# Kernel tuning notes

Hardware: AMD Instinct MI355X
Metric: run time of the kernel (lower is better)

Reference implementation:

```python
import math
import jax
import jax.numpy as jnp
from jax import lax

D_MODEL = 1024
BATCH = 4
SEQ = 4096
DEPTH = 4
DEC_BATCH = 2
DEC_SEQ = 16384

N_EVEN = (DEPTH + 1) // 2
N_ODD = DEPTH // 2
MIX_WIDTH = D_MODEL
S5_WIDTH = D_MODEL // 2
S5_GROUP = 16
S5_GROUPS = S5_WIDTH // S5_GROUP
S5_STATE = 64
RW_WIDTH = D_MODEL // 2
RW_HEAD = 64
RW_HEADS = RW_WIDTH // RW_HEAD
RW_LORA = 32
RW_DECAY_SCALE = math.exp(-0.5)
RW_GN_EPS = 64e-5
EVEN_IN = 2 * S5_WIDTH + 4 * RW_WIDTH + 2 * RW_LORA
EVEN_SPLITS = (S5_WIDTH, 2 * S5_WIDTH, 2 * S5_WIDTH + RW_WIDTH, 2 * S5_WIDTH + 2 * RW_WIDTH, 2 * S5_WIDTH + 3 * RW_WIDTH, 2 * S5_WIDTH + 4 * RW_WIDTH, 2 * S5_WIDTH + 4 * RW_WIDTH + RW_LORA)
HY_WIDTH = D_MODEL
HY_ORDER = 2
HY_BANDS = 16
HY_EMB = 1 + 2 * HY_BANDS
HY_HIDDEN = 64
HY_FAST_DECAY = 0.3
HY_SLOW_DECAY = 1.5
HY_DECAY_TARGET = 1e-2
LN_EPS = 1e-5
DN_ALPHA = (2 * DEPTH) ** 0.25
DN_BETA = (8 * DEPTH) ** -0.25


def layer_norm(x, g, b):
    xf = x.astype(jnp.float32)
    mean = jnp.mean(xf, -1, keepdims=True)
    var = jnp.mean(jnp.square(xf - mean), -1, keepdims=True)
    y = (xf - mean) * lax.rsqrt(var + LN_EPS) * g.astype(jnp.float32) + b.astype(jnp.float32)
    return y.astype(x.dtype)


def token_shift(x, mu):
    xp = jnp.pad(x, ((0, 0), (1, 1), (0, 0)))
    return x + mu * (0.5 * (xp[:, :-2] + xp[:, 2:]) - x)


def short_conv3(x, w, b):
    xp = jnp.pad(x, ((0, 0), (1, 1), (0, 0)))
    return xp[:, :-2] * w[0] + xp[:, 1:-1] * w[1] + xp[:, 2:] * w[2] + b


def diagonal_linear_scan(lam_bar, drive):
    decay = jnp.broadcast_to(lam_bar, (drive.shape[0], 1) + lam_bar.shape)

    def combine(left, right):
        a_l, b_l = left
        a_r, b_r = right
        return a_l * a_r, a_r * b_l + b_r

    _, states = lax.associative_scan(combine, (decay, drive), axis=0)
    return states


def s5_branch(u, p, i):
    f32 = jnp.float32
    bsz, L, _ = u.shape
    uf = u.astype(f32)
    b_mat = lax.complex(p["s5_b_re"][i].astype(f32), p["s5_b_im"][i].astype(f32))
    ug = uf.reshape(bsz, L, S5_GROUPS, S5_GROUP).astype(jnp.complex64)
    bu = jnp.einsum("blgp,gnp->lbgn", ug, b_mat)
    y = uf * p["s5_d"][i].astype(f32)
    for d in range(2):
        lam = lax.complex(p["s5_lambda_re"][i][d].astype(f32), p["s5_lambda_im"][i][d].astype(f32))
        dt = jnp.exp(p["s5_log_step"][i][d].astype(f32))[:, None]
        lam_bar = jnp.exp(lam * dt)
        drive = bu * ((lam_bar - 1.0) / lam)
        if d == 1:
            drive = jnp.flip(drive, 0)
        states = diagonal_linear_scan(lam_bar, drive)
        if d == 1:
            states = jnp.flip(states, 0)
        c_mat = lax.complex(p["s5_c_re"][i][d].astype(f32), p["s5_c_im"][i][d].astype(f32))
        y = y + jnp.einsum("lbgn,gpn->blgp", states, c_mat).real.reshape(bsz, L, S5_WIDTH)
    y = jax.nn.gelu(y)
    return y * jax.nn.sigmoid(y @ p["s5_glu_w"][i].astype(f32) + p["s5_glu_b"][i].astype(f32))


def rwkv7_scan(r, w, k, v, kk, b):
    bsz, L, H, N = r.shape

    def step(S, inp):
        r_t, w_t, k_t, v_t, kk_t, b_t = inp
        sa = jnp.einsum("bhvk,bhk->bhv", S, -kk_t)
        S = S * w_t[:, :, None, :] + sa[..., None] * b_t[:, :, None, :] + v_t[..., None] * k_t[:, :, None, :]
        y = jnp.einsum("bhvk,bhk->bhv", S, r_t)
        return S, y

    S0 = jnp.zeros((bsz, H, N, N), jnp.float32)
    xs = (jnp.moveaxis(r, 1, 0), jnp.moveaxis(w, 1, 0), jnp.moveaxis(k, 1, 0),
          jnp.moveaxis(v, 1, 0), jnp.moveaxis(kk, 1, 0), jnp.moveaxis(b, 1, 0))
    _, ys = lax.scan(step, S0, xs)
    return jnp.moveaxis(ys, 0, 1)


def rwkv7_branch(r, k, v, wd, ad, p, i):
    f32 = jnp.float32
    bsz, L, _ = r.shape
    hs = (bsz, L, RW_HEADS, RW_HEAD)
    mu = p["rw_mu_rkv"][i].astype(f32)
    mu_l = p["rw_mu_lora"][i].astype(f32)
    r = token_shift(r.astype(f32), mu[0])
    k = token_shift(k.astype(f32), mu[1])
    v = token_shift(v.astype(f32), mu[2])
    wt = jnp.tanh(token_shift(wd.astype(f32), mu_l[0]))
    at = token_shift(ad.astype(f32), mu_l[1])
    kk = (k * p["rw_k_k"][i].astype(f32)).reshape(hs)
    kk = kk / jnp.maximum(jnp.sqrt(jnp.sum(kk * kk, -1, keepdims=True)), 1e-12)
    rh = r.reshape(hs)
    vh = v.reshape(hs)
    k_a = p["rw_k_a"][i].astype(f32)
    outs = []
    for d in range(2):
        decay = jnp.exp(-RW_DECAY_SCALE * jax.nn.sigmoid(p["rw_w0"][i][d].astype(f32) + wt @ p["rw_w_up"][i][d].astype(f32)))
        a = jax.nn.sigmoid(p["rw_a0"][i][d].astype(f32) + at @ p["rw_a_up"][i].astype(f32))
        k_d = (k * (1.0 + (a - 1.0) * k_a)).reshape(hs)
        b_d = kk * a.reshape(hs)
        seq = (rh, decay.reshape(hs), k_d, vh, kk, b_d)
        if d == 1:
            seq = tuple(jnp.flip(t, 1) for t in seq)
        y_d = rwkv7_scan(*seq)
        outs.append(jnp.flip(y_d, 1) if d == 1 else y_d)
    y = outs[0] + outs[1]
    mean = jnp.mean(y, -1, keepdims=True)
    var = jnp.mean(jnp.square(y - mean), -1, keepdims=True)
    y = ((y - mean) * lax.rsqrt(var + RW_GN_EPS)).reshape(bsz, L, RW_WIDTH)
    y = y * p["rw_lnx_w"][i].astype(f32) + p["rw_lnx_b"][i].astype(f32)
    bonus = jnp.sum(rh * k.reshape(hs) * p["rw_r_k"][i].astype(f32), -1, keepdims=True) * vh
    return y + bonus.reshape(bsz, L, RW_WIDTH)


def even_mixer(x, p, i):
    f32 = jnp.float32
    proj = x @ p["ev_w_in"][i]
    u_a, z_a, r, k, v, z_b, wd, ad = jnp.split(proj, EVEN_SPLITS, axis=-1)
    y_a = s5_branch(u_a, p, i) * jax.nn.silu(z_a.astype(f32))
    y_b = rwkv7_branch(r, k, v, wd, ad, p, i) * jax.nn.silu(z_b.astype(f32))
    y = jnp.concatenate([y_a, y_b], axis=-1).astype(x.dtype)
    return y @ p["ev_w_out"][i]


def hyena_filters(L, p, i):
    f32 = jnp.float32
    t = jnp.linspace(0.0, 1.0, L, dtype=f32)[:, None]
    w = 2.0 * math.pi * jnp.arange(L, dtype=f32)[:, None] / L
    f = jnp.linspace(1e-4, HY_BANDS - 1, HY_BANDS, dtype=f32)[None, :]
    z = jnp.concatenate([t, jnp.cos(f * w), -jnp.sin(f * w)], axis=-1)
    freq = p["hy_f_freq"][i].astype(f32)
    h = jnp.sin(freq * (z @ p["hy_f_w1"][i].astype(f32) + p["hy_f_b1"][i].astype(f32)))
    h = jnp.sin(freq * (h @ p["hy_f_w2"][i].astype(f32) + p["hy_f_b2"][i].astype(f32)))
    h = (h @ p["hy_f_w3"][i].astype(f32)).reshape(L, 2, HY_ORDER, HY_WIDTH)
    deltas = jnp.abs(jnp.linspace(math.log(HY_DECAY_TARGET) / HY_SLOW_DECAY, math.log(HY_DECAY_TARGET) / HY_FAST_DECAY, HY_WIDTH, dtype=f32))
    h = h * jnp.exp(-t * deltas)[:, None, None, :]
    h = h * lax.rsqrt(jnp.sum(h * h, axis=(0, 1), keepdims=True))
    g = jnp.concatenate([h[:, 0], jnp.zeros((1, HY_ORDER, HY_WIDTH), f32), jnp.flip(h[1:, 1], 0)], axis=0)
    return jnp.fft.rfft(g, axis=0)


def hyena_mixer(x, p, i):
    f32 = jnp.float32
    bsz, L, _ = x.shape
    proj = x @ p["hy_w_in"][i]
    streams = short_conv3(proj[..., :3 * HY_WIDTH].astype(f32), p["hy_short_w"][i].astype(f32), p["hy_short_b"][i].astype(f32))
    v, x1, x2 = jnp.split(streams, 3, axis=-1)
    gate = proj[..., 3 * HY_WIDTH:].astype(f32)
    g_hat = hyena_filters(L, p, i)
    f_bias = p["hy_f_bias"][i].astype(f32)
    z = v
    for o, x_o in enumerate((x1, x2)):
        zc = jnp.fft.irfft(jnp.fft.rfft(z, n=2 * L, axis=1) * g_hat[:, o], n=2 * L, axis=1)[:, :L]
        z = x_o * (zc + z * f_bias[o])
    y = (z * jax.nn.silu(gate)).astype(x.dtype)
    return y @ p["hy_w_out"][i]


def encoder_trunk(x, p):
    for layer in range(DEPTH):
        i = layer // 2
        if layer % 2 == 0:
            f = even_mixer(x, p, i)
        else:
            f = hyena_mixer(x, p, i)
        x = layer_norm(DN_ALPHA * x + f, p["ln_g"][layer], p["ln_b"][layer])
    return x


def setup_inputs(seed: int = 0) -> dict:
    key = jax.random.key(seed)
    ks = iter(jax.random.split(key, 40))
    f32 = jnp.float32

    def nrm(shape, scale):
        return scale * jax.random.normal(next(ks), shape, f32)

    def unif(shape, lo, hi):
        return jax.random.uniform(next(ks), shape, f32, minval=lo, maxval=hi)

    NE, NO, G, N, P = N_EVEN, N_ODD, S5_GROUPS, S5_STATE, S5_GROUP
    return {
        "x_prompt": nrm((BATCH, SEQ, D_MODEL), 1.0),
        "x_sample": nrm((DEC_BATCH, DEC_SEQ, D_MODEL), 1.0),
        "ev_w_in": nrm((NE, D_MODEL, EVEN_IN), D_MODEL ** -0.5),
        "ev_w_out": nrm((NE, MIX_WIDTH, D_MODEL), DN_BETA * MIX_WIDTH ** -0.5),
        "s5_lambda_re": -0.5 * (1.0 + nrm((NE, 2, G, N), 0.02)),
        "s5_lambda_im": math.pi * jnp.arange(N, dtype=f32) + nrm((NE, 2, G, N), 0.01),
        "s5_log_step": unif((NE, 2, G), math.log(1e-3), math.log(1e-1)),
        "s5_b_re": nrm((NE, G, N, P), (2 * P) ** -0.5),
        "s5_b_im": nrm((NE, G, N, P), (2 * P) ** -0.5),
        "s5_c_re": nrm((NE, 2, G, P, N), (2 * N) ** -0.5),
        "s5_c_im": nrm((NE, 2, G, P, N), (2 * N) ** -0.5),
        "s5_d": nrm((NE, S5_WIDTH), 1.0),
        "s5_glu_w": nrm((NE, S5_WIDTH, S5_WIDTH), S5_WIDTH ** -0.5),
        "s5_glu_b": nrm((NE, S5_WIDTH), 0.01),
        "rw_mu_rkv": unif((NE, 3, RW_WIDTH), 0.0, 1.0),
        "rw_mu_lora": unif((NE, 2, RW_LORA), 0.0, 1.0),
        "rw_w0": jnp.linspace(-4.0, 2.0, RW_WIDTH, dtype=f32) + nrm((NE, 2, RW_WIDTH), 0.1),
        "rw_w_up": nrm((NE, 2, RW_LORA, RW_WIDTH), 0.1 * RW_LORA ** -0.5),
        "rw_a0": nrm((NE, 2, RW_WIDTH), 0.1),
        "rw_a_up": nrm((NE, RW_LORA, RW_WIDTH), 0.1 * RW_LORA ** -0.5),
        "rw_k_k": 0.85 + nrm((NE, RW_WIDTH), 0.02),
        "rw_k_a": 1.0 + nrm((NE, RW_WIDTH), 0.02),
# ... rest of the reference not shown
```

## Files before the change

### kernel.hip

```cpp
#include <hip/hip_runtime.h>
#include <hip/hip_cooperative_groups.h>
#include <cstdio>
#include <cstdint>
namespace cg = cooperative_groups;

#ifndef ONE_LAUNCH
#define ONE_LAUNCH 1
#endif

#define DEVI __device__ __forceinline__
constexpr int NT = 512;
constexpr int T = 49152;
constexpr int TPROMPT = 16384;
constexpr int LDS_BYTES = 133120;
constexpr int NPH_EVEN = 11, NPH_ODD = 6;
constexpr int NPHASES = 2 * (NPH_EVEN + NPH_ODD);

typedef __attribute__((ext_vector_type(8))) short bf16x8;
typedef __attribute__((ext_vector_type(4))) float f32x4;
typedef unsigned short ushort_t;
typedef float f32x2 __attribute__((ext_vector_type(2)));

struct Params { const float* in[38]; float* out; unsigned char* ws; int ph_lo; int ph_hi; };

// ... 187 lines not shown
#undef PG8_LDB
#undef PG8_MMA
#undef PG8_WAIT_V
#undef PG8_WAIT_L
#undef PG8_BAR
#undef PG8_SCHED
}

struct EpiEvenIn {
  static constexpr bool PERM = true, TRANS = true;
  ushort_t* ps5; ushort_t* prw;
  DEVI void operator()(const f32x4 (&acc)[2][2][4][2], const Unit& u, int wr, int wc, int fr, int fq) const {
#pragma unroll
    for (int ai = 0; ai < 2; ++ai)
#pragma unroll
      for (int m = 0; m < 4; ++m) {
        const size_t row = (size_t)u.pm * BM + ai * HALF + wr * 64 + m * 16 + fr;
#pragma unroll
        for (int bj = 0; bj < 2; ++bj) {
          const int c0 = u.pn * BM + bj * HALF + wc * 32 + 8 * fq;
          const f32x4 v0 = acc[ai][bj][m][0], v1 = acc[ai][bj][m][1];
          u32x4 o = {cvt_pk_bf16(v0[0], v0[1]), cvt_pk_bf16(v0[2], v0[3]), cvt_pk_bf16(v1[0], v1[1]), cvt_pk_bf16(v1[2], v1[3])};
          if (c0 < 1024) *(u32x4*)(ps5 + row * 1024 + c0) = o;
          else if (c0 < 3136) *(u32x4*)(prw + row * 2112 + (c0 - 1024)) = o;
        }
      }
  }
};
struct EpiHyIn {
  static constexpr bool PERM = false, TRANS = false;
  ushort_t* ph;
  DEVI void operator()(const f32x4 (&acc)[2][2][4][2], const Unit& u, int wr, int wc, int fr, int fq) const {
    int s0, L; seq_of(u.pm * BM, s0, L);
#pragma unroll
    for (int ai = 0; ai < 2; ++ai)
#pragma unroll
      for (int m = 0; m < 4; ++m) {
        const int tok = u.pm * BM + ai * HALF + wr * 64 + m * 16 + 4 * fq;
#pragma unroll
        for (int bj = 0; bj < 2; ++bj)
#pragma unroll
          for (int n = 0; n < 2; ++n) {
            const int col = u.pn * BM + bj * HALF + wc * 32 + 16 * n + fr;
            const int st = col >> 10, c = col & 1023;
            const f32x4 v = acc[ai][bj][m][n];
            ushort_t* dst = ph + (size_t)st * T * 1024 + (size_t)s0 * 1024 + (size_t)c * L + (tok - s0);
            *(uint2*)dst = uint2{cvt_pk_bf16(v[0], v[1]), cvt_pk_bf16(v[2], v[3])};
          }
      }
  }
};
struct EpiGlu {
  static constexpr bool PERM = true, TRANS = true;
  ushort_t* y; const ushort_t* ps5; const float* bias;
  DEVI void operator()(const f32x4 (&acc)[2][2][4][2], const Unit& u, int wr, int wc, int fr, int fq) const {
#pragma unroll
    for (int ai = 0; ai < 2; ++ai)
#pragma unroll
      for (int m = 0; m < 4; ++m) {
        const size_t row = (size_t)u.pm * BM + ai * HALF + wr * 64 + m * 16 + fr;
#pragma unroll
        for (int bj = 0; bj < 2; ++bj) {
          const int c0 = u.pn * BM + bj * HALF + wc * 32 + 8 * fq;
          const u32x4 a8 = *(const u32x4*)(y + row * 1024 + 512 + c0);
          const u32x4 g8 = *(const u32x4*)(ps5 + row * 1024 + 512 + c0);
          const f32x4 b0 = *(const f32x4*)(bias + c0), b1 = *(const f32x4*)(bias + c0 + 4);
          float v[8];
#pragma unroll
          for (int e = 0; e < 4; ++e) { v[e] = acc[ai][bj][m][0][e] + b0[e]; v[4 + e] = acc[ai][bj][m][1][e] + b1[e]; }
          unsigned o[4];
#pragma unroll
          for (int e = 0; e < 4; ++e) {
            const float a_lo = __uint_as_float(a8[e] << 16), a_hi = __uint_as_float(a8[e] & 0xffff0000u);
            const float g_lo = __uint_as_float(g8[e] << 16), g_hi = __uint_as_float(g8[e] & 0xffff0000u);
            const float r_lo = a_lo * sigmoidf_(v[2 * e]) * (g_lo * sigmoidf_(g_lo));
            const float r_hi = a_hi * sigmoidf_(v[2 * e + 1]) * (g_hi * sigmoidf_(g_hi));
            o[e] = cvt_pk_bf16(r_lo, r_hi);
          }
          *(u32x4*)(y + row * 1024 + c0) = u32x4{o[0], o[1], o[2], o[3]};
        }
      }
  }
};
struct EpiF32 {
  static constexpr bool PERM = false, TRANS = true;
  float* C;
  DEVI void operator()(const f32x4 (&acc)[2][2][4][2], const Unit& u, int wr, int wc, int fr, int fq) const {
#pragma unroll
    for (int ai = 0; ai < 2; ++ai)
#pragma unroll
      for (int m = 0; m < 4; ++m) {
        float* rowp = C + ((size_t)u.pm * BM + ai * HALF + wr * 64 + m * 16 + fr) * 1024 + u.pn * BM + wc * 32 + 4 * fq;
#pragma unroll
        for (int bj = 0; bj < 2; ++bj)
#pragma unroll
          for (int n = 0; n < 2; ++n) *(f32x4*)(rowp + bj * HALF + n * 16) = acc[ai][bj][m][n];
      }
  }
};
}

template <class Epi>
DEVI void run_gemm(unsigned char* lds, const ushort_t* A, int lda, const ushort_t* Bt, int N, int K, const Epi& E) {
  pg8::Gemm g; g.A = A; g.Bt = Bt; g.M = T; g.N = N; g.K = K; g.lda = lda;
  pg8::StaticOrder S; S.init(T, N, (int)gridDim.x, bidx());
  __syncthreads();
  pg8::gemm_phase<Epi>((PG8_LAS unsigned char*)lds, g, S, E);
  __syncthreads();
}

__device__ void xb_convert(const Params& p, ushort_t* XB) {
  const size_t n4 = (size_t)T * 1024 / 4, np4 = (size_t)TPROMPT * 1024 / 4;
  const float4* xp = (const float4*)p.in[I_XP]; const float4* xs = (const float4*)p.in[I_XS];
  for (size_t e = (size_t)bidx() * NT + tidx(); e < n4; e += (size_t)gridDim.x * NT) {
    const float4 v = e < np4 ? xp[e] : xs[e - np4];
    ((uint2*)XB)[e] = uint2{pack2(v.x, v.y), pack2(v.z, v.w)};
  }
}
__device__ void zero_fill(ushort_t* dst, size_t n) {
  for (size_t e = (size_t)bidx() * NT + tidx(); e < n / 8; e += (size_t)gridDim.x * NT) ((uint4*)dst)[e] = uint4{0, 0, 0, 0};
}
__device__ void hy_transpose(const ushort_t* __restrict__ PH3, ushort_t* __restrict__ Y, unsigned char* lds) {
  ushort_t* tile = (ushort_t*)lds;
  const int tid = tidx(), r = tid >> 3, c8 = (tid & 7) * 8;
  for (int t = bidx(); t < (T / 64) * 16; t += gridDim.x) {
    const int tok0 = (t >> 4) * 64, c0 = (t & 15) * 64;
    int s0, L; seq_of(tok0, s0, L);
    const uint4 v = *(const uint4*)(PH3 + (size_t)s0 * 1024 + (size_t)(c0 + r) * L + (tok0 - s0) + c8);
    __syncthreads();
    *(uint4*)(tile + r * 72 + c8) = v;
    __syncthreads();
    unsigned o[4];
#pragma unroll
    for (int e = 0; e < 4; ++e) o[e] = (unsigned)tile[(c8 + 2 * e) * 72 + r] | ((unsigned)tile[(c8 + 2 * e + 1) * 72 + r] << 16);
    *(uint4*)(Y + (size_t)(tok0 + r) * 1024 + c0 + c8) = uint4{o[0], o[1], o[2], o[3]};
  }
}

__device__ void ln_phase(const Params& p, int layer, const float* __restrict__ F, ushort_t* __restrict__ XB, bool dry = false) {
  const int lane = tidx() & 63, gw = bidx() * (NT / 64) + (tidx() >> 6), nw = gridDim.x * (NT / 64);
  const float alpha = 1.681792830507429f;
  const float4* g4 = (const float4*)(p.in[I_LNG] + layer * 1024);
  const float4* b4 = (const float4*)(p.in[I_LNB] + layer * 1024);
  const XSrc xs_ = xsrc(p);
  for (int row0 = gw; row0 < T / 2; row0 += nw) {
    float4 v[2][4];
#pragma unroll
    for (int h = 0; h < 2; ++h) {
      const int row = row0 + h * (T / 2);
      const float4* x4 = (const float4*)xrow(xs_, layer, row);
      const float4* f4 = (const float4*)(F + (size_t)row * 1024);
#pragma unroll
      for (int e = 0; e < 4; ++e) {
        const float4 a = x4[lane + 64 * e], f = f4[lane + 64 * e];
        v[h][e] = float4{alpha * a.x + f.x, alpha * a.y + f.y, alpha * a.z + f.z, alpha * a.w + f.w};
      }
    }
#pragma unroll
    for (int h = 0; h < 2; ++h) {
      const int row = row0 + h * (T / 2);
      float s = 0.f;
#pragma unroll
      for (int e = 0; e < 4; ++e) s += v[h][e].x + v[h][e].y + v[h][e].z + v[h][e].w;
      const float mean = wsum(s) * (1.f / 1024.f);
      float q = 0.f;
#pragma unroll
      for (int e = 0; e < 4; ++e) {
        v[h][e].x -= mean; v[h][e].y -= mean; v[h][e].z -= mean; v[h][e].w -= mean;
        q += v[h][e].x * v[h][e].x + v[h][e].y * v[h][e].y + v[h][e].z * v[h][e].z + v[h][e].w * v[h][e].w;
      }
      const float rs = rsqrtf(wsum(q) * (1.f / 1024.f) + 1e-5f);
      float4* o4 = (float4*)(p.out + (size_t)row * 1024);
#pragma unroll
      for (int e = 0; e < 4; ++e) {
        const float4 g = g4[lane + 64 * e], b = b4[lane + 64 * e];
        const float4 o = float4{v[h][e].x * rs * g.x + b.x, v[h][e].y * rs * g.y + b.y, v[h][e].z * rs * g.z + b.z, v[h][e].w * rs * g.w + b.w};
        if (!dry) o4[lane + 64 * e] = o;
        if (XB) ((uint2*)(XB + (size_t)row * 1024))[lane + 64 * e] = uint2{pack2(o.x, o.y), pack2(o.z, o.w)};
      }
    }
  }
}

struct cplx { float x, y; };
DEVI cplx cmul(cplx a, cplx b) { return cplx{a.x * b.x - a.y * b.y, a.x * b.y + a.y * b.x}; }
DEVI void s5_consts(const Params& p, int i, int d, int g, int n, cplx& lb, cplx& coef) {
  const int idx = ((i * 2 + d) * 32 + g) * 64 + n;
  const float lre = p.in[I_LRE][idx], lim = p.in[I_LIM][idx];
  const float dt = expf(p.in[I_LSTEP][(i * 2 + d) * 32 + g]);
  const float mag = expf(lre * dt);
  float sn, cs; sincosf(lim * dt, &sn, &cs);
  lb = cplx{mag * cs, mag * sn};
  const float nr = lb.x - 1.f, ni = lb.y, den = 1.f / (lre * lre + lim * lim);
  coef = cplx{(nr * lre + ni * lim) * den, (ni * lre - nr * lim) * den};
}
DEVI void s5_load_u(const ushort_t* PS5, int tok0, int g, int lane, uint4& a, uint4& b) {
  const uint4* src = (const uint4*)(PS5 + (size_t)(tok0 + lane) * 1024 + g * 16);
  a = src[0]; b = src[1];
}
DEVI void s5_store_u(float* U, int lane, const uint4& a, const uint4& b) {
  float4* d = (float4*)(U + lane * 16);
  d[0] = float4{__uint_as_float(a.x << 16), __uint_as_float(a.x & 0xffff0000u), __uint_as_float(a.y << 16), __uint_as_float(a.y & 0xffff0000u)};
  d[1] = float4{__uint_as_float(a.z << 16), __uint_as_float(a.z & 0xffff0000u), __uint_as_float(a.w << 16), __uint_as_float(a.w & 0xffff0000u)};
  d[2] = float4{__uint_as_float(b.x << 16), __uint_as_float(b.x & 0xffff0000u), __uint_as_float(b.y << 16), __uint_as_float(b.y & 0xffff0000u)};
  d[3] = float4{__uint_as_float(b.z << 16), __uint_as_float(b.z & 0xffff0000u), __uint_as_float(b.w << 16), __uint_as_float(b.w & 0xffff0000u)};
}
DEVI f32x2 cmul2(f32x2 a, f32x2 b) { return f32x2{a.x, a.x} * b + f32x2{a.y, a.y} * f32x2{-b.y, b.x}; }
#define S5_BU2(Urow, acc2)                                                            \
  {                                                                                   \
    const float4* u4 = (const float4*)(Urow);                                         \
    _Pragma("unroll") for (int pp = 0; pp < 4; ++pp) {                                \
      const float4 u = u4[pp];                                                        \
      acc2 = B2[4 * pp] * f32x2{u.x, u.x} + acc2; acc2 = B2[4 * pp + 1] * f32x2{u.y, u.y} + acc2; \
      acc2 = B2[4 * pp + 2] * f32x2{u.z, u.z} + acc2; acc2 = B2[4 * pp + 3] * f32x2{u.w, u.w} + acc2; \
    }                                                                                 \
  }

__device__ void s5_passA(const Params& p, int i, unsigned char* lds) {
  const ushort_t* PS5 = (const ushort_t*)(p.ws + OFF_PS5);
  cplx* CAR = (cplx*)(p.ws + OFF_CAR);
  const int lane = tidx() & 63, wave = tidx() >> 6;
  float* U = (float*)(lds + wave * 8448);
  for (int item = bidx() * 8 + wave; item < 192 * 32; item += gridDim.x * 8) {
    const int q = item >> 5, g = item & 31;
    cplx lb0, c0, lb1, c1;
    s5_consts(p, i, 0, g, lane, lb0, c0);
    s5_consts(p, i, 1, g, lane, lb1, c1);
    const f32x2 l0 = {lb0.x, lb0.y}, l1 = {lb1.x, lb1.y};
    f32x2 B2[16];
#pragma unroll
    for (int pp = 0; pp < 16; ++pp) B2[pp] = f32x2{p.in[I_BRE][((i * 32 + g) * 64 + lane) * 16 + pp], p.in[I_BIM][((i * 32 + g) * 64 + lane) * 16 + pp]};
    f32x2 xf = {0.f, 0.f}, xb = {0.f, 0.f}, pw = {1.f, 0.f};
    uint4 ua, ub;
    s5_load_u(PS5, q * 256, g, lane, ua, ub);
    for (int sb = 0; sb < 4; ++sb) {
      wave_sync();
      s5_store_u(U, lane, ua, ub);
// ... 106 lines not shown
}

struct RwConst { float mur, muk, muv, mul, w0, a0, kk, ka; };
struct RwRow { float r, k, v, l; };
DEVI RwRow rw_load_row(const ushort_t* PRW, int tok, int s0, int L, int h, int lane) {
  RwRow o{0.f, 0.f, 0.f, 0.f};
  if (tok >= s0 && tok < s0 + L) {
    const ushort_t* row = PRW + (size_t)tok * 2112;
    const int cc = h * 64 + lane;
    o.r = bf2f(row[cc]); o.k = bf2f(row[512 + cc]); o.v = bf2f(row[1024 + cc]); o.l = bf2f(row[2048 + lane]);
  }
  return o;
}
DEVI void rw_prologue(const RwRow& rm, const RwRow& rc, const RwRow& rn, int lane, const RwConst& c, const float* WU, const float* AU,
                      float* LT, float* Wd, float* KKd, float* BBd, float* KDd, float* RRd, float* VVd) {
  const float rr = rc.r + c.mur * (0.5f * (rm.r + rn.r) - rc.r);
  const float kx = rc.k + c.muk * (0.5f * (rm.k + rn.k) - rc.k);
  const float vv = rc.v + c.muv * (0.5f * (rm.v + rn.v) - rc.v);
  float ll = rc.l + c.mul * (0.5f * (rm.l + rn.l) - rc.l);
  ll = lane < 32 ? fast_tanh(ll) : ll;
  wave_sync();
  LT[lane] = ll;
  wave_sync();
  float accw = c.w0, acca = c.a0;
#pragma unroll 2
  for (int j = 0; j < 32; j += 4) {
    float4 lw = *(const float4*)(LT + j), la = *(const float4*)(LT + 32 + j);
    accw += lw.x * WU[(j + 0) * 64 + lane] + lw.y * WU[(j + 1) * 64 + lane] + lw.z * WU[(j + 2) * 64 + lane] + lw.w * WU[(j + 3) * 64 + lane];
    acca += la.x * AU[(j + 0) * 64 + lane] + la.y * AU[(j + 1) * 64 + lane] + la.z * AU[(j + 2) * 64 + lane] + la.w * AU[(j + 3) * 64 + lane];
  }
  const float dec = __builtin_amdgcn_exp2f(-0.8750387749145276f * fast_sigmoid(accw));
  const float a = fast_sigmoid(acca);
  const float kkr = kx * c.kk;
  const float ss = wsum_fast(kkr * kkr);
  const float kkn = kkr * __builtin_amdgcn_rsqf(fmaxf(ss, 1e-24f));
  Wd[lane] = dec; KKd[lane] = kkn; BBd[lane] = kkn * a; KDd[lane] = kx * (1.f + (a - 1.f) * c.ka); RRd[lane] = rr; VVd[lane] = vv;
}

template <int NS>
DEVI void rw_prologue_blk(const RwRow* R, int lane, const RwConst& c, const bf16x8* BF, int dir, ushort_t* LTm,
                          float* Wd, float* KKd, float* BBd, float* KDd, float* RRd, float* VVd) {
#pragma unroll
  for (int e = 0; e < NS; ++e) {
    const RwRow& rm = R[e]; const RwRow& rc = R[e + 1]; const RwRow& rn = R[e + 2];
    const float rr = rc.r + c.mur * (0.5f * (rm.r + rn.r) - rc.r);
    const float kx = rc.k + c.muk * (0.5f * (rm.k + rn.k) - rc.k);
    const float vv = rc.v + c.muv * (0.5f * (rm.v + rn.v) - rc.v);
    float ll = rc.l + c.mul * (0.5f * (rm.l + rn.l) - rc.l);
    ll = lane < 32 ? fast_tanh(ll) : ll;
    RRd[e * 64 + lane] = rr; VVd[e * 64 + lane] = vv; KDd[e * 64 + lane] = kx;
    LTm[e * 72 + lane] = f2bf(ll);
  }
  wave_sync();
  {
    const int row = lane & (NS - 1), kq8 = (lane >> 4) * 8;
    const bf16x8 aw = *(const bf16x8*)(LTm + row * 72 + kq8);
    const bf16x8 aa = *(const bf16x8*)(LTm + row * 72 + 32 + kq8);
#pragma unroll
    for (int nt = 0; nt < 4; ++nt) {
      const f32x4 z = {0.f, 0.f, 0.f, 0.f};
      const f32x4 dw = __builtin_amdgcn_mfma_f32_16x16x32_bf16(aw, BF[(dir * 4 + nt) * 64 + lane], z, 0, 0, 0);
      const f32x4 da = __builtin_amdgcn_mfma_f32_16x16x32_bf16(aa, BF[(8 + nt) * 64 + lane], z, 0, 0, 0);
      if ((lane >> 4) < NS / 4) {
#pragma unroll
        for (int r = 0; r < 4; ++r) {
          const int o = ((lane >> 4) * 4 + r) * 64 + nt * 16 + (lane & 15);
          Wd[o] = dw[r]; BBd[o] = da[r];
        }
      }
    }
  }
  wave_sync();
#pragma unroll
  for (int e = 0; e < NS; ++e) {
    const float accw = c.w0 + Wd[e * 64 + lane], acca = c.a0 + BBd[e * 64 + lane], kx = KDd[e * 64 + lane];
    const float dec = __builtin_amdgcn_exp2f(-0.8750387749145276f * fast_sigmoid(accw));
    const float a = fast_sigmoid(acca);
    const float kkr = kx * c.kk;
    const float ss = wsum_fast(kkr * kkr);
    const float kkn = kkr * __builtin_amdgcn_rsqf(fmaxf(ss, 1e-24f));
    Wd[e * 64 + lane] = dec; KKd[e * 64 + lane] = kkn; BBd[e * 64 + lane] = kkn * a; KDd[e * 64 + lane] = kx * (1.f + (a - 1.f) * c.ka);
  }
}
DEVI void rw_fill_bf(const Params& p, int i, int h, bf16x8* BF, int tid) {
  for (int e = tid; e < 768; e += NT) {
    const int which = e >> 8, nt = (e >> 6) & 3, l = e & 63;
    const int n = nt * 16 + (l & 15), k0 = (l >> 4) * 8;
    const float* src = which < 2 ? p.in[I_WUP] + ((size_t)(i * 2 + which) * 32) * 512 : p.in[I_AUP] + ((size_t)i * 32) * 512;
    bf16x8 v;
#pragma unroll
    for (int jj = 0; jj < 8; ++jj) v[jj] = (short)f2bf(src[(size_t)(k0 + jj) * 512 + h * 64 + n]);
    BF[e] = v;
  }
}

DEVI float dpp_f(float x, const int ctrl_sel) {
  int xi = __builtin_bit_cast(int, x), r;
  if (ctrl_sel == 0) r = __builtin_amdgcn_mov_dpp(xi, 0xB1, 0xf, 0xf, true);
  else if (ctrl_sel == 1) r = __builtin_amdgcn_mov_dpp(xi, 0x4E, 0xf, 0xf, true);
  else r = __builtin_amdgcn_mov_dpp(xi, 0x141, 0xf, 0xf, true);
  return __builtin_bit_cast(float, r);
}
DEVI float red8(float x) { x += dpp_f(x, 0); x += dpp_f(x, 1); x += dpp_f(x, 2); return x; }

#define RW_LOAD8(dst2, base)                                                        \
  { const float4 _a = *(const float4*)(base), _b = *(const float4*)((base) + 4);    \
    dst2[0] = f32x2{_a.x, _a.y}; dst2[1] = f32x2{_a.z, _a.w}; dst2[2] = f32x2{_b.x, _b.y}; dst2[3] = f32x2{_b.z, _b.w}; }

__device__ void rwkv_scan1(const Params& p, int i, unsigned char* lds) {
  const ushort_t* PRW = (const ushort_t*)(p.ws + OFF_PRW);
  float* CH = (float*)(p.ws + OFF_PS5);
  float* YR = (float*)(p.ws + OFF_YS);
  const int tid = tidx(), lane = tid & 63, wave = tid >> 6, pair = wave >> 1, role = (wave ^ (wave >> 2)) & 1;
  const int vq = lane >> 3, kq = lane & 7;
  bf16x8* BF = (bf16x8*)lds;
  float* WV = (float*)(lds + 12288 + pair * 14592);
  float* Wd = WV, *KKd = WV + 512, *BBd = WV + 1024, *KDd = WV + 1536, *RRd = WV + 2048, *VVd = WV + 2560;
  ushort_t* LTm = (ushort_t*)(WV + 3072) + role * 576;
  {
    float4* z = (float4*)YR;
    for (size_t e = (size_t)bidx() * NT + tid; e < (size_t)T * 512 / 4; e += (size_t)gridDim.x * NT) z[e] = float4{0.f, 0.f, 0.f, 0.f};
  }
  for (int bi = bidx(); bi < 768; bi += gridDim.x) {
    const int h = bi / 96, rem = bi % 96;
    const int dir = pair >> 1, q = rem * 2 + (pair & 1);
    __syncthreads();
    rw_fill_bf(p, i, h, BF, tid);
    __syncthreads();
    RwConst c;
    const int cc = h * 64 + lane;
    c.mur = p.in[I_MURKV][(i * 3 + 0) * 512 + cc]; c.muk = p.in[I_MURKV][(i * 3 + 1) * 512 + cc]; c.muv = p.in[I_MURKV][(i * 3 + 2) * 512 + cc];
    c.mul = p.in[I_MULORA][i * 64 + lane];
    c.w0 = p.in[I_W0][(i * 2 + dir) * 512 + cc]; c.a0 = p.in[I_A0][(i * 2 + dir) * 512 + cc];
    c.kk = p.in[I_KK][i * 512 + cc]; c.ka = p.in[I_KA][i * 512 + cc];
    const size_t it = ((size_t)(q * 8 + h) * 2 + dir);
    int sq0, sqL; seq_of(q * 256, sq0, sqL);
    float* Op = CH + it * 8192 + (role ? 0 : 4096);
    f32x2 S2[8][4];
    int diag = (role && vq == kq) ? 1 : 0;
    asm volatile("" : "+v"(diag));
#pragma unroll
    for (int r = 0; r < 8; ++r)
#pragma unroll
      for (int jj = 0; jj < 4; ++jj) S2[r][jj] = f32x2{(diag && (2 * jj == r)) ? 1.f : 0.f, (diag && (2 * jj + 1 == r)) ? 1.f : 0.f};
    const float vsel = role ? 0.f : 1.f;
    for (int blk = 0; blk < 32; ++blk) {
      {
        RwRow R[6];
#pragma unroll
        for (int j = 0; j < 6; ++j) {
          const int st = blk * 8 + role * 4 + j - 1;
          R[j] = rw_load_row(PRW, dir ? (q * 256 + 255 - st) : (q * 256 + st), sq0, sqL, h, lane);
        }
        {
          const int s = role * 4;
          rw_prologue_blk<4>(R, lane, c, BF, dir, LTm, Wd + s * 64, KKd + s * 64, BBd + s * 64, KDd + s * 64, RRd + s * 64, VVd + s * 64);
        }
      }
      __syncthreads();
#pragma unroll 2
      for (int s = 0; s < 8; ++s) {
        f32x2 kk2[4], w2[4], b2[4], kd2[4], vv2[4];
        RW_LOAD8(kk2, KKd + s * 64 + 8 * kq);
        RW_LOAD8(vv2, VVd + s * 64 + 8 * vq);
        RW_LOAD8(w2, Wd + s * 64 + 8 * kq);
        RW_LOAD8(b2, BBd + s * 64 + 8 * kq);
        RW_LOAD8(kd2, KDd + s * 64 + 8 * kq);
        float sa[8];
#pragma unroll
        for (int r = 0; r < 8; ++r) {
          f32x2 a = S2[r][0] * kk2[0];
          a = S2[r][1] * kk2[1] + a; a = S2[r][2] * kk2[2] + a; a = S2[r][3] * kk2[3] + a;
          sa[r] = -red8(a.x + a.y);
        }
#pragma unroll
        for (int r = 0; r < 8; ++r) {
          const float vr = ((r & 1) ? vv2[r >> 1].y : vv2[r >> 1].x) * vsel;
          const f32x2 sa2 = f32x2{sa[r], sa[r]}, v2 = f32x2{vr, vr};
#pragma unroll
          for (int jj = 0; jj < 4; ++jj) S2[r][jj] = S2[r][jj] * w2[jj] + sa2 * b2[jj] + v2 * kd2[jj];
        }
      }
      __syncthreads();
    }
#pragma unroll
    for (int r = 0; r < 8; ++r) {
      float* dst = Op + (8 * vq + r) * 64 + 8 * kq;
      *(float4*)dst = float4{S2[r][0].x, S2[r][0].y, S2[r][1].x, S2[r][1].y};
      *(float4*)(dst + 4) = float4{S2[r][2].x, S2[r][2].y, S2[r][3].x, S2[r][3].y};
    }
  }
}

__device__ void rwkv_scan3(const Params& p, int i, unsigned char* lds, bool dry = false) {
  const ushort_t* PRW = (const ushort_t*)(p.ws + OFF_PRW);
  float* CH = (float*)(p.ws + OFF_PS5);
  float* YR = (float*)(p.ws + OFF_YS);
  const int tid = tidx(), lane = tid & 63, wave = tid >> 6;
  const int vq = lane >> 3, kq = lane & 7;
  bf16x8* BF = (bf16x8*)lds;
  float* WV = (float*)(lds + 12288 + wave * 13440);
  float* Wd = WV, *KKd = WV + 512, *BBd = WV + 1024, *KDd = WV + 1536, *RRd = WV + 2048, *VVd = WV + 2560;
  ushort_t* LTm = (ushort_t*)(WV + 3072);
  for (int bi = bidx(); bi < 384; bi += gridDim.x) {
    const int h = bi / 48, cgp = bi % 48;
    const int dir = wave >> 2, q = cgp * 4 + (wave & 3);
    __syncthreads();
    rw_fill_bf(p, i, h, BF, tid);
    __syncthreads();
    RwConst c;
    const int cc = h * 64 + lane;
    c.mur = p.in[I_MURKV][(i * 3 + 0) * 512 + cc]; c.muk = p.in[I_MURKV][(i * 3 + 1) * 512 + cc]; c.muv = p.in[I_MURKV][(i * 3 + 2) * 512 + cc];
    c.mul = p.in[I_MULORA][i * 64 + lane];
    c.w0 = p.in[I_W0][(i * 2 + dir) * 512 + cc]; c.a0 = p.in[I_A0][(i * 2 + dir) * 512 + cc];
    c.kk = p.in[I_KK][i * 512 + cc]; c.ka = p.in[I_KA][i * 512 + cc];
    const size_t it = ((size_t)(q * 8 + h) * 2 + dir);
    int sq0, sqL; seq_of(q * 256, sq0, sqL);
    const float* Qp = CH + it * 8192 + 4096;
    f32x2 S2[8][4];
#pragma unroll
    for (int r = 0; r < 8; ++r) {
      const float* src = Qp + (8 * vq + r) * 64 + 8 * kq;
      const float4 a = *(const float4*)src, b = *(const float4*)(src + 4);
      S2[r][0] = f32x2{a.x, a.y}; S2[r][1] = f32x2{a.z, a.w}; S2[r][2] = f32x2{b.x, b.y}; S2[r][3] = f32x2{b.z, b.w};
    }
    for (int blk = 0; blk < 32; ++blk) {
      {
        RwRow R[10];
#pragma unroll
        for (int j = 0; j < 10; ++j) {
          const int st = blk * 8 + j - 1;
          R[j] = rw_load_row(PRW, dir ? (q * 256 + 255 - st) : (q * 256 + st), sq0, sqL, h, lane);
        }
        rw_prologue_blk<8>(R, lane, c, BF, dir, LTm, Wd, KKd, BBd, KDd, RRd, VVd);
      }
      wave_sync();
#pragma unroll 2
      for (int s = 0; s < 8; ++s) {
        f32x2 kk2[4], w2[4], b2[4], kd2[4], vv2[4], r2[4];
        RW_LOAD8(kk2, KKd + s * 64 + 8 * kq);
        RW_LOAD8(vv2, VVd + s * 64 + 8 * vq);
        RW_LOAD8(w2, Wd + s * 64 + 8 * kq);
        RW_LOAD8(b2, BBd + s * 64 + 8 * kq);
        RW_LOAD8(kd2, KDd + s * 64 + 8 * kq);
        RW_LOAD8(r2, RRd + s * 64 + 8 * kq);
        float sa[8];
#pragma unroll
        for (int r = 0; r < 8; ++r) {
          f32x2 a = S2[r][0] * kk2[0];
          a = S2[r][1] * kk2[1] + a; a = S2[r][2] * kk2[2] + a; a = S2[r][3] * kk2[3] + a;
          sa[r] = -red8(a.x + a.y);
        }
        float ysel = 0.f;
#pragma unroll
        for (int r = 0; r < 8; ++r) {
          const float vr = (r & 1) ? vv2[r >> 1].y : vv2[r >> 1].x;
          const f32x2 sa2 = f32x2{sa[r], sa[r]}, v2 = f32x2{vr, vr};
          f32x2 ya = f32x2{0.f, 0.f};
#pragma unroll
          for (int jj = 0; jj < 4; ++jj) {
            S2[r][jj] = S2[r][jj] * w2[jj] + sa2 * b2[jj] + v2 * kd2[jj];
            ya = S2[r][jj] * r2[jj] + ya;
          }
          const float yr = red8(ya.x + ya.y);
          ysel = (kq == r) ? yr : ysel;
        }
        const int st = blk * 8 + s;
        const int tok = dir ? (q * 256 + 255 - st) : (q * 256 + st);
        if (!dry) atomicAdd(YR + (size_t)tok * 512 + h * 64 + lane, ysel);
      }
      wave_sync();
    }
  }
}

__device__ void rwkv_carry(const Params& p, unsigned char* lds, bool dry = false) {
  float* CH = (float*)(p.ws + OFF_PS5);
  float* Ps = (float*)lds;
  float* Ss = Ps + 4096;
  const int tid = tidx(), v = tid >> 4, ks = (tid & 15) * 4;
  for (int bi = bidx(); bi < 192; bi += gridDim.x) {
    const int half = bi & 1, dir = (bi >> 1) & 1, h = (bi >> 2) & 7, s = bi >> 5;
    int cs, n;
    if (s < 4) { cs = s * 16; n = 16; } else { cs = 64 + (s - 4) * 64; n = 64; }
    float4 cur{0.f, 0.f, 0.f, 0.f};
    float4 pq0, pq1, qv;
    {
      const int q = dir ? (cs + n - 1) : cs;
      const float* Pp = CH + ((size_t)(q * 8 + h) * 2 + dir) * 8192;
      pq0 = ((const float4*)Pp)[tid]; pq1 = ((const float4*)Pp)[tid + 512];
      qv = *(const float4*)(Pp + 4096 + (half * 32 + v) * 64 + ks);
    }
// ... 349 lines not shown
      }
      *(float4*)(Z1 + sq * L + t0) = float4{z1[0], z1[1], z1[2], z1[3]};
      *(float4*)(Z1 + sq * L + t0 + 4) = float4{z1[4], z1[5], z1[6], z1[7]};
    }
    __syncthreads();
    fft_dif<LOGN, NSEQ>(buf);
    spectrum_mul<LOGN, NSEQ>(buf, GS1);
    __syncthreads();
    fft_dit_inv<LOGN, NSEQ>(buf);
    for (int w = tid; w < NSEQ * (L / 8); w += NT) {
      const int sq = w >> LOG8, t0 = (w & (L / 8 - 1)) * 8;
      const int s0 = (LOGN == 14) ? (TPROMPT + (b0 + sq) * 16384) : ((b0 + sq) * 4096);
      const ushort_t* px2 = PH + (size_t)s0 * 1024 + (size_t)c * L + (size_t)2 * T * 1024;
      ushort_t* pg = (ushort_t*)px2 + (size_t)T * 1024;
      float xb[8]; conv8(px2, 2, t0, xb);
      const float4 za = *(const float4*)(Z1 + sq * L + t0), zb = *(const float4*)(Z1 + sq * L + t0 + 4);
      const float z1[8] = {za.x, za.y, za.z, za.w, zb.x, zb.y, zb.z, zb.w};
      const uint4 gv = *(const uint4*)(pg + t0);
      const unsigned gw[4] = {gv.x, gv.y, gv.z, gv.w};
      unsigned o[4];
#pragma unroll
      for (int j = 0; j < 4; ++j) {
        const float2 zc = buf[sq * Lc + swz((t0 >> 1) + j)];
        const float g0 = __uint_as_float(gw[j] << 16), g1 = __uint_as_float(gw[j] & 0xffff0000u);
        const float y0 = xb[2 * j] * (zc.x + z1[2 * j] * fb1) * (g0 * fast_sigmoid(g0));
        const float y1 = xb[2 * j + 1] * (zc.y + z1[2 * j + 1] * fb1) * (g1 * fast_sigmoid(g1));
        o[j] = pack2(y0, y1);
      }
      if (!dry) *(uint4*)(pg + t0) = uint4{o[0], o[1], o[2], o[3]};
    }
  }
}

__device__ void hy_conv_phase(const Params& p, int i, unsigned char* lds, bool dry = false) {
  for (int it = bidx(); it < 2048; it += gridDim.x) {
    if (it < 1024) hy_conv_item<14>(p, i, it, lds, dry);
    else hy_conv_item<12>(p, i, it - 1024, lds, dry);
    __syncthreads();
  }
}

__device__ void prep_even(const Params& p, int i, unsigned char* lds) {
  ushort_t* WB = (ushort_t*)(p.ws + OFF_WB);
  ushort_t* WinT = WB; ushort_t* WoutT = WB + 3328 * 1024; ushort_t* GluT = WoutT + 1024 * 1024;
  transpose_bf16(p.in[I_EWIN] + (size_t)i * 1024 * 3136, WinT, 1024, 3136, lds);
  zero_fill(WinT + 3136 * 1024, 192 * 1024);
  transpose_bf16(p.in[I_EWOUT] + (size_t)i * 1024 * 1024, WoutT, 1024, 1024, lds);
  transpose_bf16(p.in[I_GLUW] + (size_t)i * 512 * 512, GluT, 512, 512, lds);
}
__device__ void prep_odd(const Params& p, int i, unsigned char* lds) {
  ushort_t* WB = (ushort_t*)(p.ws + OFF_WB);
  transpose_bf16(p.in[I_HWIN] + (size_t)i * 1024 * 4096, WB, 1024, 4096, lds);
  transpose_bf16(p.in[I_HWOUT] + (size_t)i * 1024 * 1024, WB + 4096 * 1024, 1024, 1024, lds);
  hy_filter_mlp(p, i);
}
#ifndef PROBE_MASK
#define PROBE_MASK 0
#endif
#ifndef PH_MASK
#define PH_MASK 0x1ffff
#endif
#define PHM(n) ((PH_MASK >> (n)) & 1)
DEVI void run_phase(const Params& p, int ph, unsigned char* lds, bool dry = false) {
  const int layer = ph < NPH_EVEN ? 0 : ph < NPH_EVEN + NPH_ODD ? 1 : ph < 2 * NPH_EVEN + NPH_ODD ? 2 : 3;
  const int base = layer == 0 ? 0 : layer == 1 ? NPH_EVEN : layer == 2 ? NPH_EVEN + NPH_ODD : 2 * NPH_EVEN + NPH_ODD;
  const int sp = ph - base, i = layer >> 1;
  unsigned char* ws = p.ws;
  ushort_t* WB = (ushort_t*)(ws + OFF_WB);
  if ((layer & 1) == 0) {
    ushort_t* WinT = WB; ushort_t* WoutT = WB + 3328 * 1024; ushort_t* GluT = WoutT + 1024 * 1024;
    switch (sp) {
      case 0: if (PHM(0)) {
        prep_even(p, 0, lds);
        xb_convert(p, (ushort_t*)(ws + OFF_Y));
        } break;
      case 1: if (PHM(1)) run_gemm(lds, (const ushort_t*)(ws + OFF_Y), 1024, WinT, 3328, 1024, pg8::EpiEvenIn{(ushort_t*)(ws + OFF_PS5), (ushort_t*)(ws + OFF_PRW)}); break;
      case 2: if (PHM(2)) s5_passA(p, i, lds); break;
      case 3: if (PHM(3)) s5_passC(p, i, lds); break;
      case 4: if (PHM(4)) run_gemm(lds, (const ushort_t*)(ws + OFF_Y) + 512, 1024, GluT, 512, 512, pg8::EpiGlu{(ushort_t*)(ws + OFF_Y), (const ushort_t*)(ws + OFF_PS5), p.in[I_GLUB] + i * 512}); break;
      case 5: if (PHM(5)) rwkv_scan1(p, i, lds); break;
      case 6: if (PHM(6)) rwkv_carry(p, lds, dry); break;
      case 7: if (PHM(7)) rwkv_scan3(p, i, lds, dry); break;
      case 8: if (PHM(8)) rwkv_post(p, i); break;
      case 9: if (PHM(9)) run_gemm(lds, (const ushort_t*)(ws + OFF_Y), 1024, WoutT, 1024, 1024, pg8::EpiF32{(float*)(ws + OFF_PRW)}); break;
      case 10: if (PHM(10)) { if (!dry) prep_odd(p, i, lds); ln_phase(p, layer, (const float*)(ws + OFF_PRW), (ushort_t*)(ws + OFF_XB_ODD), dry); } break;
    }
  } else {
    ushort_t* HinT = WB; ushort_t* HoutT = WB + 4096 * 1024;
    switch (sp) {
      case 0: break;
      case 1: if (PHM(12)) run_gemm(lds, (const ushort_t*)(ws + OFF_XB_ODD), 1024, HinT, 4096, 1024, pg8::EpiHyIn{(ushort_t*)(ws + OFF_PH)}); break;
      case 2: if (PHM(13)) hy_conv_phase(p, i, lds, dry); break;
      case 3: if (PHM(14)) hy_transpose((const ushort_t*)(ws + OFF_PH + 3 * SZ1), (ushort_t*)(ws + OFF_PH), lds); break;
      case 4: if (PHM(15)) run_gemm(lds, (const ushort_t*)(ws + OFF_PH), 1024, HoutT, 1024, 1024, pg8::EpiF32{(float*)(ws + OFF_PH + SZ1)}); break;
      case 5: if (PHM(16)) { if (!dry && layer < 3) prep_even(p, i + 1, lds); ln_phase(p, layer, (const float*)(ws + OFF_PH + SZ1), layer < 3 ? (ushort_t*)(ws + OFF_Y) : (ushort_t*)nullptr, dry); } break;
    }
  }
}

#define LAS __attribute__((address_space(3)))
#define XB_TMO      128
#define XB_XCNT(j)  (256  + 64 * (j))
#define XB_XSUB(j)  (1280 + 64 * (j))
#define XB_XGEN(j)  (2304 + 64 * (j))
#define XB_TOP      3328
#define XB_TOPGEN   3392
#define XCD_BAR_WORDS 3456
#define XB_SPIN_CAP (1u << 18)
#define LAS __attribute__((address_space(3)))

__device__ __forceinline__ unsigned xb_ld(unsigned* p)              { return __hip_atomic_load(p, __ATOMIC_RELAXED, __HIP_MEMORY_SCOPE_AGENT); }
__device__ __forceinline__ unsigned xb_add(unsigned* p, unsigned v) { return __hip_atomic_fetch_add(p, v, __ATOMIC_RELAXED, __HIP_MEMORY_SCOPE_AGENT); }
__device__ __forceinline__ unsigned xb_xcc_id() { return (unsigned)__builtin_amdgcn_s_getreg((3 << 11) | 20) & 0xFu; }
#define XB_SPIN(cond, bar) do { unsigned _sp = 0; while (cond) { __builtin_amdgcn_s_sleep(1); \
    if ((++_sp & 255u) == 0u) { if (xb_ld(&(bar)[XB_TMO])) break; if (_sp > XB_SPIN_CAP) { atomicAdd(&(bar)[XB_TMO], 1u); break; } } } } while (0)

struct XcdBarrier {
    unsigned* bar; unsigned x;
    volatile LAS unsigned* st;
};

__device__ __forceinline__ XcdBarrier xcd_barrier_post(unsigned* bar, volatile LAS unsigned* st) {
    XcdBarrier b; b.bar = bar; b.x = xb_xcc_id(); b.st = st;
    if (threadIdx.x == 0) (void)xb_add(&bar[XB_XCNT(b.x)], 1u);
    return b;
}
__device__ __forceinline__ void xcd_barrier_complete(unsigned* bar, unsigned x, unsigned& nloc, unsigned& nx) {
    const unsigned G = gridDim.x * gridDim.y * gridDim.z;
    unsigned sum, cnt, mine, sp = 0u;
    for (;;) {
        sum = 0u; cnt = 0u; mine = 0u;
#pragma unroll
        for (unsigned j = 0; j < 16; ++j) { const unsigned c = xb_ld(&bar[XB_XCNT(j)]); sum += c; cnt += (c > 0u) ? 1u : 0u; mine = (j == x) ? c : mine; }
        if (sum == G) break;
        __builtin_amdgcn_s_sleep(1);
        if ((++sp & 255u) == 0u) { if (xb_ld(&bar[XB_TMO])) break; if (sp > XB_SPIN_CAP) { atomicAdd(&bar[XB_TMO], 1u); break; } }
    }
    nloc = mine > 0u ? mine : 1u; nx = cnt > 0u ? cnt : 1u;
}

__device__ __forceinline__ void xcd_barrier(const XcdBarrier& b) {
    asm volatile("s_waitcnt vmcnt(0)" ::: "memory");
    __syncthreads();
    if (threadIdx.x == 0) {
        unsigned* bar = b.bar;
        __builtin_amdgcn_s_waitcnt(0);
        unsigned nloc = b.st[0], nx = b.st[1];
        if (nloc == 0u) { xcd_barrier_complete(bar, b.x, nloc, nx); b.st[0] = nloc; b.st[1] = nx; }
        const unsigned old = xb_add(&bar[XB_XSUB(b.x)], 1u);
        const unsigned gen = old / nloc;
        if (old + 1u == (gen + 1u) * nloc) {
            __builtin_amdgcn_fence(__ATOMIC_RELEASE, "agent");
            asm volatile("s_waitcnt vmcnt(0)" ::: "memory");
            const unsigned og = xb_add(&bar[XB_TOP], 1u);
            const unsigned tg = og / nx;
            if (og + 1u == (tg + 1u) * nx) xb_add(&bar[XB_TOPGEN], 1u);
            else XB_SPIN(xb_ld(&bar[XB_TOPGEN]) == tg, bar);
            __builtin_amdgcn_fence(__ATOMIC_ACQUIRE, "agent");
            xb_add(&bar[XB_XGEN(b.x)], 1u);
            asm volatile("s_waitcnt vmcnt(0)" ::: "memory");
        } else {
            XB_SPIN(xb_ld(&bar[XB_XGEN(b.x)]) == gen, bar);
            __builtin_amdgcn_fence(__ATOMIC_ACQUIRE, "agent");
            asm volatile("s_waitcnt vmcnt(0)" ::: "memory");
        }
    }
    __syncthreads();
}


#if ONE_LAUNCH
__global__ void __launch_bounds__(NT) fwd_kernel(Params p) {
  extern __shared__ __attribute__((aligned(16))) unsigned char lds[];
#if ONE_LAUNCH
  cg::grid_group grid = cg::this_grid();
#endif
#if ONE_LAUNCH
  volatile LAS unsigned* xb_st = (volatile LAS unsigned*)(lds + LDS_BYTES - 16);
// ... 82 lines not shown
```

Before: 12.33 ms.

## Store output-projection GEMM results as bf16 and rebalance RWKV scan work per half-block

The output-projection GEMM epilogues now write bf16 instead of fp32, and the LayerNorm phase reads and widens bf16. This halves the bytes written and reread for the mixer output. Separately, the RWKV scan phase splits each block into two halves of four waves, each with its own LDS weight copy, and uses a three-way work assignment per block pair so more directions/heads are processed per block. The bf16 intermediate loses precision before the residual LayerNorm, and the new scan schedule leaves half-blocks idle in the second round.

```diff
diff --git a/kernel.hip b/kernel.hip
--- a/kernel.hip
+++ b/kernel.hip
@@ -293,19 +293,20 @@
       }
   }
 };
-struct EpiF32 {
-  static constexpr bool PERM = false, TRANS = true;
-  float* C;
+struct EpiF16 {
+  static constexpr bool PERM = true, TRANS = true;
+  ushort_t* C;
   DEVI void operator()(const f32x4 (&acc)[2][2][4][2], const Unit& u, int wr, int wc, int fr, int fq) const {
 #pragma unroll
     for (int ai = 0; ai < 2; ++ai)
 #pragma unroll
       for (int m = 0; m < 4; ++m) {
-        float* rowp = C + ((size_t)u.pm * BM + ai * HALF + wr * 64 + m * 16 + fr) * 1024 + u.pn * BM + wc * 32 + 4 * fq;
-#pragma unroll
-        for (int bj = 0; bj < 2; ++bj)
-#pragma unroll
-          for (int n = 0; n < 2; ++n) *(f32x4*)(rowp + bj * HALF + n * 16) = acc[ai][bj][m][n];
+        ushort_t* rowp = C + ((size_t)u.pm * BM + ai * HALF + wr * 64 + m * 16 + fr) * 1024 + u.pn * BM + wc * 32 + 8 * fq;
+#pragma unroll
+        for (int bj = 0; bj < 2; ++bj) {
+          const f32x4 v0 = acc[ai][bj][m][0], v1 = acc[ai][bj][m][1];
+          *(u32x4*)(rowp + bj * HALF) = u32x4{cvt_pk_bf16(v0[0], v0[1]), cvt_pk_bf16(v0[2], v0[3]), cvt_pk_bf16(v1[0], v1[1]), cvt_pk_bf16(v1[2], v1[3])};
+        }
       }
   }
 };
@@ -348,7 +349,7 @@
   }
 }
 
-__device__ void ln_phase(const Params& p, int layer, const float* __restrict__ F, ushort_t* __restrict__ XB, bool dry = false) {
+__device__ void ln_phase(const Params& p, int layer, const ushort_t* __restrict__ F, ushort_t* __restrict__ XB, bool dry = false) {
   const int lane = tidx() & 63, gw = bidx() * (NT / 64) + (tidx() >> 6), nw = gridDim.x * (NT / 64);
   const float alpha = 1.681792830507429f;
   const float4* g4 = (const float4*)(p.in[I_LNG] + layer * 1024);
@@ -360,10 +361,12 @@
     for (int h = 0; h < 2; ++h) {
       const int row = row0 + h * (T / 2);
       const float4* x4 = (const float4*)xrow(xs_, layer, row);
-      const float4* f4 = (const float4*)(F + (size_t)row * 1024);
+      const uint2* f2 = (const uint2*)(F + (size_t)row * 1024);
 #pragma unroll
       for (int e = 0; e < 4; ++e) {
-        const float4 a = x4[lane + 64 * e], f = f4[lane + 64 * e];
+        const float4 a = x4[lane + 64 * e];
+        const uint2 fw = f2[lane + 64 * e];
+        const float4 f = float4{__uint_as_float(fw.x << 16), __uint_as_float(fw.x & 0xffff0000u), __uint_as_float(fw.y << 16), __uint_as_float(fw.y & 0xffff0000u)};
         v[h][e] = float4{alpha * a.x + f.x, alpha * a.y + f.y, alpha * a.z + f.z, alpha * a.w + f.w};
       }
     }
@@ -636,8 +639,8 @@
     Wd[e * 64 + lane] = dec; KKd[e * 64 + lane] = kkn; BBd[e * 64 + lane] = kkn * a; KDd[e * 64 + lane] = kx * (1.f + (a - 1.f) * c.ka);
   }
 }
-DEVI void rw_fill_bf(const Params& p, int i, int h, bf16x8* BF, int tid) {
-  for (int e = tid; e < 768; e += NT) {
+DEVI void rw_fill_bf(const Params& p, int i, int h, bf16x8* BF, int tid, int nthr = NT) {
+  for (int e = tid; e < 768; e += nthr) {
     const int which = e >> 8, nt = (e >> 6) & 3, l = e & 63;
     const int n = nt * 16 + (l & 15), k0 = (l >> 4) * 8;
     const float* src = which < 2 ? p.in[I_WUP] + ((size_t)(i * 2 + which) * 32) * 512 : p.in[I_AUP] + ((size_t)i * 32) * 512;
@@ -752,16 +755,22 @@
   float* YR = (float*)(p.ws + OFF_YS);
   const int tid = tidx(), lane = tid & 63, wave = tid >> 6;
   const int vq = lane >> 3, kq = lane & 7;
-  bf16x8* BF = (bf16x8*)lds;
-  float* WV = (float*)(lds + 12288 + wave * 13440);
+  const int half = wave >> 2;
+  bf16x8* BF = (bf16x8*)lds + half * 768;
+  float* WV = (float*)(lds + 24576 + wave * 13440);
   float* Wd = WV, *KKd = WV + 512, *BBd = WV + 1024, *KDd = WV + 1536, *RRd = WV + 2048, *VVd = WV + 2560;
   ushort_t* LTm = (ushort_t*)(WV + 3072);
-  for (int bi = bidx(); bi < 384; bi += gridDim.x) {
-    const int h = bi / 48, cgp = bi % 48;
-    const int dir = wave >> 2, q = cgp * 4 + (wave & 3);
-    __syncthreads();
-    rw_fill_bf(p, i, h, BF, tid);
-    __syncthreads();
+  for (int tb2 = bidx() * 2; tb2 < 512; tb2 += gridDim.x * 2)
+  for (int rnd = 0; rnd < 2; ++rnd) {
+    const int tb = tb2 >> 1;
+    const int hi = tb * 3 + (rnd == 0 ? half : 2);
+    const bool active = (rnd == 0) || (half == 0);
+    const int h = hi / 96, rem = hi % 96, cgp = rem >> 1, dir = rem & 1;
+    const int q = cgp * 4 + (wave & 3);
+    __syncthreads();
+    if (active) rw_fill_bf(p, i, h, BF, tid & 255, 256);
+    __syncthreads();
+    if (!active) continue;
     RwConst c;
     const int cc = h * 64 + lane;
     c.mur = p.in[I_MURKV][(i * 3 + 0) * 512 + cc]; c.muk = p.in[I_MURKV][(i * 3 + 1) * 512 + cc]; c.muv = p.in[I_MURKV][(i * 3 + 2) * 512 + cc];
@@ -1277,8 +1286,8 @@
       case 6: if (PHM(6)) rwkv_carry(p, lds, dry); break;
       case 7: if (PHM(7)) rwkv_scan3(p, i, lds, dry); break;
       case 8: if (PHM(8)) rwkv_post(p, i); break;
-      case 9: if (PHM(9)) run_gemm(lds, (const ushort_t*)(ws + OFF_Y), 1024, WoutT, 1024, 1024, pg8::EpiF32{(float*)(ws + OFF_PRW)}); break;
-      case 10: if (PHM(10)) { if (!dry) prep_odd(p, i, lds); ln_phase(p, layer, (const float*)(ws + OFF_PRW), (ushort_t*)(ws + OFF_XB_ODD), dry); } break;
+      case 9: if (PHM(9)) run_gemm(lds, (const ushort_t*)(ws + OFF_Y), 1024, WoutT, 1024, 1024, pg8::EpiF16{(ushort_t*)(ws + OFF_PRW)}); break;
+      case 10: if (PHM(10)) { if (!dry) prep_odd(p, i, lds); ln_phase(p, layer, (const ushort_t*)(ws + OFF_PRW), (ushort_t*)(ws + OFF_XB_ODD), dry); } break;
     }
   } else {
     ushort_t* HinT = WB; ushort_t* HoutT = WB + 4096 * 1024;
@@ -1287,8 +1296,8 @@
       case 1: if (PHM(12)) run_gemm(lds, (const ushort_t*)(ws + OFF_XB_ODD), 1024, HinT, 4096, 1024, pg8::EpiHyIn{(ushort_t*)(ws + OFF_PH)}); break;
       case 2: if (PHM(13)) hy_conv_phase(p, i, lds, dry); break;
       case 3: if (PHM(14)) hy_transpose((const ushort_t*)(ws + OFF_PH + 3 * SZ1), (ushort_t*)(ws + OFF_PH), lds); break;
-      case 4: if (PHM(15)) run_gemm(lds, (const ushort_t*)(ws + OFF_PH), 1024, HoutT, 1024, 1024, pg8::EpiF32{(float*)(ws + OFF_PH + SZ1)}); break;
-      case 5: if (PHM(16)) { if (!dry && layer < 3) prep_even(p, i + 1, lds); ln_phase(p, layer, (const float*)(ws + OFF_PH + SZ1), layer < 3 ? (ushort_t*)(ws + OFF_Y) : (ushort_t*)nullptr, dry); } break;
+      case 4: if (PHM(15)) run_gemm(lds, (const ushort_t*)(ws + OFF_PH), 1024, HoutT, 1024, 1024, pg8::EpiF16{(ushort_t*)(ws + OFF_PH + SZ1)}); break;
+      case 5: if (PHM(16)) { if (!dry && layer < 3) prep_even(p, i + 1, lds); ln_phase(p, layer, (const ushort_t*)(ws + OFF_PH + SZ1), layer < 3 ? (ushort_t*)(ws + OFF_Y) : (ushort_t*)nullptr, dry); } break;
     }
   }
 }
```

After: 11.95 ms. -3.1%, faster.
